# Optimization experiments

Hardware: AMD Instinct MI355X
Metric: run time of the kernel (lower is better)

The kernel has to match this reference:

```python
"""Two layers of a bidirectional hybrid encoder trunk with parallel head groups.

Each layer: adaLN modulation of a parameter-free LayerNorm of the stream by a
per-sequence conditioning vector c; ONE combined input projection whose columns
are partitioned into
  group A (chunked spatial-gating MLP, gMLP style, 8 channel groups x 128),
  group B (2-D neighbourhood attention over the 64-wide token grid, 16 heads x 64),
each with its own SiLU gate path (Mamba-style widening); the gated group outputs
are concatenated and passed through ONE output projection; then DeepNorm
post-LayerNorm: x <- LN(alpha * x + (1 + gate_c) * y).

Inputs:  x (BATCH, SEQ, D_MODEL), c (BATCH, D_MODEL), per-layer weights stacked on a
leading DEPTH axis.  Output: (BATCH, SEQ, D_MODEL).
"""
import jax, jax.numpy as jnp
from jax import lax
import numpy as np

D_MODEL = 2048
BATCH = 2
SEQ = 8192
DEPTH = 2

D_MIX = D_MODEL
D_SGU = D_MIX // 2
D_NA = D_MIX - D_SGU
SGU_CHUNK = 128
SGU_GROUP = 128
SGU_GROUPS = D_SGU // SGU_GROUP
NA_HEAD_DIM = 64
NA_HEADS = D_NA // NA_HEAD_DIM
GRID_W = 64
NA_KH_MAX = 8
NA_KW = 16
NA_QC = 16
NA_KC = NA_QC + NA_KW
IN_SPLITS = (D_SGU, 2 * D_SGU, 3 * D_SGU, 3 * D_SGU + D_NA, 3 * D_SGU + 2 * D_NA, 3 * D_SGU + 3 * D_NA)
D_IN = 3 * D_SGU + 4 * D_NA
DEEPNORM_ALPHA = (2 * DEPTH) ** 0.25
DEEPNORM_BETA = (8 * DEPTH) ** -0.25
ADA_SCALE = 0.1
LN_EPS = 1e-5


def _layernorm(x, g=None, b=None):
    xf = x.astype(jnp.float32)
    mu = jnp.mean(xf, axis=-1, keepdims=True)
    var = jnp.mean(jnp.square(xf - mu), axis=-1, keepdims=True)
    y = (xf - mu) * lax.rsqrt(var + LN_EPS)
    if g is not None:
        y = y * g.astype(jnp.float32) + b.astype(jnp.float32)
    return y.astype(x.dtype)


def _spatial_gating(u, v, z, norm_g, norm_b, w_s, b_s):
    """u * (W_s LN(v) + b) * silu(z), W_s mixing the 128 positions of each chunk, per channel group."""
    B, T, _ = u.shape
    n_chunks = T // SGU_CHUNK
    vg = v.reshape(B, T, SGU_GROUPS, SGU_GROUP)
    vg = _layernorm(vg, norm_g.reshape(SGU_GROUPS, SGU_GROUP), norm_b.reshape(SGU_GROUPS, SGU_GROUP))
    vc = vg.reshape(B, n_chunks, SGU_CHUNK, SGU_GROUPS, SGU_GROUP)
    sv = jnp.einsum('gpq,bnqgc->bnpgc', w_s, vc) + b_s.T[None, None, :, :, None]
    return u * sv.reshape(B, T, D_SGU) * jax.nn.silu(z)


def _na_tables(rows):
    """Static index tables for the clamped 2-D neighbourhood (numpy, from static shapes)."""
    kh = min(NA_KH_MAX, rows)
    r = np.arange(rows)
    row_start = np.clip(r - kh // 2, 0, rows - kh)
    row_bias_idx = row_start[:, None] + np.arange(kh)[None, :] - r[:, None] + NA_KH_MAX - 1
    ncb = GRID_W // NA_QC
    qc0 = np.arange(ncb) * NA_QC
    band_start = np.clip(qc0 - NA_KW // 2, 0, GRID_W - NA_KC)
    band_cols = band_start[:, None] + np.arange(NA_KC)[None, :]
    q_cols = qc0[:, None] + np.arange(NA_QC)[None, :]
    win_start = np.clip(q_cols - NA_KW // 2, 0, GRID_W - NA_KW)
    col_valid = ((band_cols[:, None, :] >= win_start[:, :, None])
                 & (band_cols[:, None, :] < win_start[:, :, None] + NA_KW))
    col_bias_idx = np.clip(band_cols[:, None, :] - q_cols[:, :, None] + NA_KW - 1, 0, 2 * NA_KW - 2)
    return (kh, row_start.astype(np.int32), row_bias_idx.astype(np.int32),
            band_cols.astype(np.int32), col_valid, col_bias_idx.astype(np.int32))


def _neighbourhood_attention(q, k, v, rpb):
    """q, k, v: (B, T, H, dh); each query attends to its clamped kh x NA_KW grid window."""
    B, T, H, dh = q.shape
    rows = T // GRID_W
    kh, row_start, row_bias_idx, band_cols, col_valid, col_bias_idx = _na_tables(rows)
    ncb = GRID_W // NA_QC
    to_grid = lambda a: a.reshape(B, rows, GRID_W, H, dh).transpose(0, 3, 1, 2, 4)
    kg, vg = to_grid(k), to_grid(v)
    q_rows = to_grid(q).reshape(B, H, rows, ncb, NA_QC, dh).transpose(2, 0, 1, 3, 4, 5)
    valid = jnp.asarray(col_valid)[None, None, :, :, None, :]
    col_bias_idx = jnp.asarray(col_bias_idx)[:, :, None, :]
    band_cols = jnp.asarray(band_cols)
    scale = dh ** -0.5

    def one_row(args):
        q_r, rs, rbi = args
        k_r = lax.dynamic_slice_in_dim(kg, rs, kh, axis=2)
        v_r = lax.dynamic_slice_in_dim(vg, rs, kh, axis=2)
        k_b = jnp.take(k_r, band_cols, axis=3)
        v_b = jnp.take(v_r, band_cols, axis=3)
        s = jnp.einsum('bhcqd,bhicxd->bhcqix', q_r, k_b).astype(jnp.float32) * scale
        bias = rpb[:, rbi[None, None, :, None], col_bias_idx]
        s = jnp.where(valid, s + bias[None].astype(jnp.float32), -1e30)
        p = jax.nn.softmax(s.reshape(B, H, ncb, NA_QC, kh * NA_KC), axis=-1)
        p = p.reshape(s.shape).astype(v.dtype)
        return jnp.einsum('bhcqix,bhicxd->bhcqd', p, v_b)

    out = lax.map(one_row, (q_rows, jnp.asarray(row_start), jnp.asarray(row_bias_idx)))
    out = out.reshape(rows, B, H, GRID_W, dh).transpose(1, 0, 3, 2, 4)
    return out.reshape(B, T, H * dh)


def setup_inputs(seed: int = 0) -> dict:
    key = jax.random.key(seed)
    ks = jax.random.split(key, 14)
    f32 = jnp.float32
    n = lambda k, s: jax.random.normal(k, s, f32)
    return {
        "x": n(ks[0], (BATCH, SEQ, D_MODEL)),
        "c": n(ks[1], (BATCH, D_MODEL)),
        "w_ada": n(ks[2], (DEPTH, D_MODEL, 3 * D_MODEL)) * (D_MODEL ** -0.5) * ADA_SCALE,
        "b_ada": n(ks[3], (DEPTH, 3 * D_MODEL)) * 0.01,
        "w_in": n(ks[4], (DEPTH, D_MODEL, D_IN)) * (D_MODEL ** -0.5),
        "sgu_norm_g": 1.0 + 0.02 * n(ks[5], (DEPTH, D_SGU)),
        "sgu_norm_b": 0.02 * n(ks[6], (DEPTH, D_SGU)),
        "w_spatial": n(ks[7], (DEPTH, SGU_GROUPS, SGU_CHUNK, SGU_CHUNK)) * (SGU_CHUNK ** -0.5),
        "b_spatial": 1.0 + 0.02 * n(ks[8], (DEPTH, SGU_GROUPS, SGU_CHUNK)),
        "rpb": 0.1 * n(ks[9], (DEPTH, NA_HEADS, 2 * NA_KH_MAX - 1, 2 * NA_KW - 1)),
        "w_out": n(ks[10], (DEPTH, D_MIX, D_MODEL)) * (D_MIX ** -0.5) * DEEPNORM_BETA,
        "ln_g": 1.0 + 0.02 * n(ks[11], (DEPTH, D_MODEL)),
        "ln_b": 0.02 * n(ks[12], (DEPTH, D_MODEL)),
    }


def reference(x, c, w_ada, b_ada, w_in, sgu_norm_g, sgu_norm_b, w_spatial, b_spatial, rpb, w_out, ln_g, ln_b):
    B, T, _ = x.shape
    for l in range(DEPTH):
        mod = jax.nn.silu(c) @ w_ada[l] + b_ada[l]
        shift, scale, gate = jnp.split(mod[:, None, :], 3, axis=-1)
        h = _layernorm(x) * (1.0 + scale) + shift
        proj = h @ w_in[l]
        u, v, z_a, q, k, v_b, z_b = jnp.split(proj, IN_SPLITS, axis=-1)
        y_a = _spatial_gating(jax.nn.gelu(u, approximate=False), jax.nn.gelu(v, approximate=False), z_a,
                              sgu_norm_g[l], sgu_norm_b[l], w_spatial[l], b_spatial[l])
        hs = (B, T, NA_HEADS, NA_HEAD_DIM)
        y_b = _neighbourhood_attention(q.reshape(hs), k.reshape(hs), v_b.reshape(hs), rpb[l]) * jax.nn.silu(z_b)
        y = jnp.concatenate([y_a, y_b], axis=-1) @ w_out[l]
        x = _layernorm(DEEPNORM_ALPHA * x + (1.0 + gate) * y, ln_g[l], ln_b[l])
    return x
```

## Files before the change

kernel.hip:

```cpp
#include <hip/hip_runtime.h>
#include <cstdio>
#include <cstdint>

#ifndef MK_N_LAUNCHES
#define MK_N_LAUNCHES 1
#endif

#define LAS __attribute__((address_space(3)))
#define GAS __attribute__((address_space(1)))
typedef unsigned short bf16_t;
typedef short bf16x8 __attribute__((ext_vector_type(8)));
typedef float f32x4 __attribute__((ext_vector_type(4)));
typedef float f32x2 __attribute__((ext_vector_type(2)));
typedef unsigned u32x4 __attribute__((ext_vector_type(4)));
typedef unsigned u32x2 __attribute__((ext_vector_type(2)));

constexpr int BATCH = 2, T = 8192, D = 2048, M = BATCH * T, DIN = 7168, DS = 1024, NG = 8, NH = 16, DEPTH = 2;
constexpr int NMOD = 3 * D;
constexpr float LN_EPS = 1e-5f;
constexpr float DN_ALPHA = 1.4142135623730951f;

typedef __bf16 bf16v2 __attribute__((ext_vector_type(2)));
__device__ __forceinline__ unsigned cvt_pk_bf16(float lo, float hi) { const f32x2 v = {lo, hi}; const bf16v2 r = __builtin_convertvector(v, bf16v2); return __builtin_bit_cast(unsigned, r); }
__device__ __forceinline__ float bf_lo(unsigned w) { return __builtin_bit_cast(float, w << 16); }
// ... 133 lines not shown
#define PG8_SA(b, h) (((b) * 2 + (h)) * HTB)
#define PG8_SB(b, h) ((4 + (b) * 2 + (h)) * HTB)
#define PG8_STAGE(bufoff, gbase, voff) do { _Pragma("unroll") for (int _i = 0; _i < 2; ++_i) \
        __builtin_amdgcn_global_load_lds((const unsigned*)((const char*)(gbase) + (voff)[_i]), (LAS unsigned*)(lds + (bufoff) + ldsw + _i * 8192), 16, 0, 0); } while (0)
#define PG8_LDA(dst, b, h) do { _Pragma("unroll") for (int m = 0; m < 4; ++m) _Pragma("unroll") for (int k = 0; k < 2; ++k) dst[m][k] = *(const LAS bf16x8*)(lds + PG8_SA(b, h) + aoff + m * 2048 + k * 1024); } while (0)
#define PG8_LDB(dst, b, h) do { _Pragma("unroll") for (int n = 0; n < 2; ++n) _Pragma("unroll") for (int k = 0; k < 2; ++k) dst[n][k] = *(const LAS bf16x8*)(lds + PG8_SB(b, h) + boff + n * 2048 + k * 1024); } while (0)
#define PG8_MMA(ai, bj, At, Bt) do { __builtin_amdgcn_sched_barrier(0); _Pragma("unroll") for (int m = 0; m < 4; ++m) _Pragma("unroll") for (int n = 0; n < 2; ++n) _Pragma("unroll") for (int k = 0; k < 2; ++k) \
        acc[ai][bj][m][n] = __builtin_amdgcn_mfma_f32_16x16x32_bf16(Bt[n][k], At[m][k], acc[ai][bj][m][n], 0, 0, 0); __builtin_amdgcn_sched_barrier(0); } while (0)
#define PG8_WAIT_V(n) asm volatile("s_waitcnt vmcnt(" #n ")" ::: "memory")
#define PG8_WAIT_L(n) asm volatile("s_waitcnt lgkmcnt(" #n ")" ::: "memory")
#define PG8_BAR __builtin_amdgcn_s_barrier()
#define PG8_SCHED __builtin_amdgcn_sched_barrier(0)
#define PG8_UA(u) ((const char*)((u).kind ? g.A1 : g.A0) + (size_t)(u).pm * tstep)
#define PG8_UB(u) ((const char*)((u).kind ? g.B1 : g.B0) + (size_t)(u).pn * tstep)
    Unit cur, nxt; int ui = 0;
    if (!S.next(0, cur)) return;
    f32x4 acc[2][2][4][2];
#pragma unroll
    for (int a = 0; a < 2; ++a)
#pragma unroll
        for (int b = 0; b < 2; ++b)
#pragma unroll
            for (int m = 0; m < 4; ++m)
#pragma unroll
                for (int n = 0; n < 2; ++n) acc[a][b][m][n] = (f32x4){0.f, 0.f, 0.f, 0.f};
    bf16x8 At[4][2], B0[2][2], B1[2][2];
    const char* cA = PG8_UA(cur); const char* cB = PG8_UB(cur);
    PG8_STAGE(PG8_SB(0, 0), cB, voffB); PG8_STAGE(PG8_SB(0, 1), cB + hstep, voffB); PG8_STAGE(PG8_SA(0, 0), cA, voffA); PG8_STAGE(PG8_SA(0, 1), cA + hstep, voffA);
    if (wr == 1) PG8_BAR;
    PG8_WAIT_V(2); PG8_BAR;
    PG8_STAGE(PG8_SB(1, 0), cB + kstep, voffB); PG8_STAGE(PG8_SA(1, 0), cA + kstep, voffA); PG8_STAGE(PG8_SB(1, 1), cB + hstep + kstep, voffB);
    PG8_WAIT_V(6); PG8_BAR;
    for (;;) {
        const bool has_next = S.next(ui + 1, nxt);
        const char* nA = has_next ? PG8_UA(nxt) : cA; const char* nB = has_next ? PG8_UB(nxt) : cB;
        for (int t = 0; t < nt; t += 2) {
            const bool last = (t == nt - 2);
            const char* a1 = cA + (size_t)(t + 1) * kstep;
            const char* a2 = last ? nA : cA + (size_t)(t + 2) * kstep; const char* b2 = last ? nB : cB + (size_t)(t + 2) * kstep;
            const char* a3 = a2 + kstep; const char* b3 = b2 + kstep;
            PG8_LDB(B0, 0, 0); PG8_LDB(B1, 0, 1); PG8_SCHED; PG8_LDA(At, 0, 0); PG8_STAGE(PG8_SA(1, 1), a1 + hstep, voffA);
            PG8_WAIT_V(8); PG8_WAIT_L(0); PG8_BAR; PG8_MMA(0, 0, At, B0); PG8_MMA(0, 1, At, B1); PG8_BAR; PG8_SCHED;
            PG8_LDA(At, 0, 1); PG8_STAGE(PG8_SB(0, 0), b2, voffB); PG8_STAGE(PG8_SB(0, 1), b2 + hstep, voffB); PG8_STAGE(PG8_SA(0, 0), a2, voffA);
            PG8_WAIT_V(8); PG8_WAIT_L(0); PG8_BAR; PG8_MMA(1, 0, At, B0); PG8_MMA(1, 1, At, B1); PG8_BAR; PG8_SCHED;
            PG8_LDB(B0, 1, 0); PG8_LDB(B1, 1, 1); PG8_SCHED; PG8_LDA(At, 1, 0); PG8_STAGE(PG8_SA(0, 1), a2 + hstep, voffA);
            PG8_WAIT_V(8); PG8_WAIT_L(0); PG8_BAR; PG8_MMA(0, 0, At, B0); PG8_MMA(0, 1, At, B1); PG8_BAR; PG8_SCHED;
            PG8_LDA(At, 1, 1); PG8_STAGE(PG8_SB(1, 0), b3, voffB); PG8_STAGE(PG8_SB(1, 1), b3 + hstep, voffB); PG8_STAGE(PG8_SA(1, 0), a3, voffA);
            PG8_WAIT_V(8); PG8_WAIT_L(0); PG8_BAR; PG8_MMA(1, 0, At, B0); PG8_MMA(1, 1, At, B1); PG8_BAR; PG8_SCHED;
        }
        if (wr == 0) PG8_BAR;
        E(acc, cur, wr, wc, fr, fq);
        if (!has_next) break;
#pragma unroll
        for (int a = 0; a < 2; ++a)
#pragma unroll
            for (int b = 0; b < 2; ++b)
#pragma unroll
                for (int m = 0; m < 4; ++m)
#pragma unroll
                    for (int n = 0; n < 2; ++n) acc[a][b][m][n] = (f32x4){0.f, 0.f, 0.f, 0.f};
        cur = nxt; cA = nA; cB = nB; ++ui;
        if (wr == 1) PG8_BAR;
    }
    PG8_WAIT_V(0);
    PG8_BAR;
#undef PG8_SA
#undef PG8_SB
#undef PG8_STAGE
#undef PG8_LDA
#undef PG8_LDB
#undef PG8_MMA
#undef PG8_WAIT_V
#undef PG8_WAIT_L
#undef PG8_BAR
#undef PG8_SCHED
#undef PG8_UA
#undef PG8_UB
}
}

constexpr size_t MiB = 1u << 20;
constexpr size_t WS_CTL = 0, CTL_ZERO_BYTES = 64 * 1024;
constexpr size_t WS_MOD = 1 * MiB;
constexpr size_t WS_WSB = 1 * MiB + 512 * 1024;
constexpr size_t WS_WIN = 2 * MiB;
constexpr size_t WS_WOUT = 58 * MiB;
constexpr size_t WS_H = 80 * MiB;
constexpr size_t WS_GA = 144 * MiB, WS_VG = 176 * MiB, WS_Q = 208 * MiB, WS_K = 240 * MiB, WS_ZB = 272 * MiB, WS_VT = 304 * MiB;
constexpr size_t WS_Y = 144 * MiB;
constexpr size_t WS_Y0 = 336 * MiB;
constexpr size_t WS_END = 400 * MiB;
static_assert(WS_K - WS_Q == (size_t)M * DS * 2 && WS_ZB - WS_K == (size_t)M * DS * 2, "EpiProj indexes Q|K|ZB as one array");
static_assert((4096 + 3 * 3456) * 4 <= 64 * 1024, "control words inside the memset region");
constexpr int CW_BAR = 4096, CW_HANDOFF = 64;

constexpr int RING_BYTES = 131072, LDS_BYTES = 163840, LDSCTL_OFF = LDS_BYTES - 1024, MISC_OFF = LDSCTL_OFF + 320;

typedef GAS unsigned gu32;
#define RLX_AGENT __ATOMIC_RELAXED, __HIP_MEMORY_SCOPE_AGENT
#define LDS_WAIT() asm volatile("s_waitcnt lgkmcnt(0)" ::: "memory")

#define XB_TMO      128
#define XB_XCNT(j)  (256  + 64 * (j))
#define XB_XSUB(j)  (1280 + 64 * (j))
#define XB_XGEN(j)  (2304 + 64 * (j))
#define XB_TOP      3328
#define XB_TOPGEN   3392
#define XCD_BAR_WORDS 3456
#define XB_SPIN_CAP (1u << 18)
__device__ __forceinline__ unsigned xb_ld(unsigned* p)              { return __hip_atomic_load(p, __ATOMIC_RELAXED, __HIP_MEMORY_SCOPE_AGENT); }
__device__ __forceinline__ unsigned xb_add(unsigned* p, unsigned v) { return __hip_atomic_fetch_add(p, v, __ATOMIC_RELAXED, __HIP_MEMORY_SCOPE_AGENT); }
__device__ __forceinline__ unsigned xb_xcc_id() { return (unsigned)__builtin_amdgcn_s_getreg((3 << 11) | 20) & 0xFu; }
#define XB_SPIN(cond, bar) do { unsigned _sp = 0; while (cond) { __builtin_amdgcn_s_sleep(1); \
    if ((++_sp & 255u) == 0u) { if (xb_ld(&(bar)[XB_TMO])) break; if (_sp > XB_SPIN_CAP) { atomicAdd(&(bar)[XB_TMO], 1u); break; } } } } while (0)
struct XcdBarrier { unsigned* bar; unsigned x; volatile LAS unsigned* st; unsigned expect; };
__device__ __forceinline__ XcdBarrier xcd_barrier_post(unsigned* bar, volatile LAS unsigned* st, unsigned expect) {
    XcdBarrier b; b.bar = bar; b.x = xb_xcc_id(); b.st = st; b.expect = expect;
    if (threadIdx.x == 0) (void)xb_add(&bar[XB_XCNT(b.x)], 1u);
    return b;
}
__device__ __forceinline__ void xcd_barrier_complete(unsigned* bar, unsigned x, unsigned G, unsigned& nloc, unsigned& nx) {
    unsigned sum, cnt, mine, sp = 0u;
    for (;;) {
        sum = 0u; cnt = 0u; mine = 0u;
#pragma unroll
        for (unsigned j = 0; j < 16; ++j) { const unsigned c = xb_ld(&bar[XB_XCNT(j)]); sum += c; cnt += (c > 0u) ? 1u : 0u; mine = (j == x) ? c : mine; }
        if (sum == G) break;
        __builtin_amdgcn_s_sleep(1);
        if ((++sp & 255u) == 0u) { if (xb_ld(&bar[XB_TMO])) break; if (sp > XB_SPIN_CAP) { atomicAdd(&bar[XB_TMO], 1u); break; } }
    }
    nloc = mine > 0u ? mine : 1u; nx = cnt > 0u ? cnt : 1u;
}
__device__ __forceinline__ void xcd_barrier(const XcdBarrier& b) {
    asm volatile("s_waitcnt vmcnt(0)" ::: "memory");
    __syncthreads();
    if (threadIdx.x == 0) {
        unsigned* bar = b.bar;
        __builtin_amdgcn_s_waitcnt(0);
        unsigned nloc = b.st[0], nx = b.st[1];
        if (nloc == 0u) { xcd_barrier_complete(bar, b.x, b.expect, nloc, nx); b.st[0] = nloc; b.st[1] = nx; }
        const unsigned old = xb_add(&bar[XB_XSUB(b.x)], 1u);
        const unsigned gen = old / nloc;
        if (old + 1u == (gen + 1u) * nloc) {
            __builtin_amdgcn_fence(__ATOMIC_RELEASE, "agent");
            asm volatile("s_waitcnt vmcnt(0)" ::: "memory");
            const unsigned og = xb_add(&bar[XB_TOP], 1u);
            const unsigned tg = og / nx;
            if (og + 1u == (tg + 1u) * nx) xb_add(&bar[XB_TOPGEN], 1u);
            else XB_SPIN(xb_ld(&bar[XB_TOPGEN]) == tg, bar);
            __builtin_amdgcn_fence(__ATOMIC_ACQUIRE, "agent");
            xb_add(&bar[XB_XGEN(b.x)], 1u);
            asm volatile("s_waitcnt vmcnt(0)" ::: "memory");
        } else {
            XB_SPIN(xb_ld(&bar[XB_XGEN(b.x)]) == gen, bar);
            __builtin_amdgcn_fence(__ATOMIC_ACQUIRE, "agent");
            asm volatile("s_waitcnt vmcnt(0)" ::: "memory");
        }
    }
    __syncthreads();
}

struct Frame {
    LAS unsigned char* lds;
    int tid, lane, wave, vcu, G;
};

#define DPP_ADD(v, ctrl) ((v) + __builtin_bit_cast(float, __builtin_amdgcn_update_dpp(0, __builtin_bit_cast(int, (v)), (ctrl), 0xf, 0xf, true)))
__device__ __forceinline__ float wave_sum(float v) {
    v = DPP_ADD(v, 0xB1);
    v = DPP_ADD(v, 0x4E);
    v = DPP_ADD(v, 0x141);
    v = DPP_ADD(v, 0x140);
    const int vi = __builtin_bit_cast(int, v);
    const float r0 = __builtin_bit_cast(float, __builtin_amdgcn_readlane(vi, 0)), r1 = __builtin_bit_cast(float, __builtin_amdgcn_readlane(vi, 16));
    const float r2 = __builtin_bit_cast(float, __builtin_amdgcn_readlane(vi, 32)), r3 = __builtin_bit_cast(float, __builtin_amdgcn_readlane(vi, 48));
    return (r0 + r1) + (r2 + r3);
}

__device__ __forceinline__ void p0_transpose_item(const float* W, int N, bf16_t* WT, int K, int k0, int n0, int drow0, LAS float* scr, int lane) {
#pragma unroll 8
    for (int i = 0; i < 32; ++i) { const int kk = 2 * i + (lane >> 5); scr[kk * 33 + (lane & 31)] = __builtin_nontemporal_load(W + (size_t)(k0 + kk) * N + n0 + (lane & 31)); }
    LDS_WAIT(); asm volatile("" ::: "memory");
    const int c = lane & 7;
#pragma unroll
    for (int j = 0; j < 4; ++j) { const int n = (lane >> 3) + 8 * j; const LAS float* s = scr + (8 * c) * 33 + n;
        u32x4 o; o.x = cvt_pk_bf16(s[0 * 33], s[1 * 33]); o.y = cvt_pk_bf16(s[2 * 33], s[3 * 33]); o.z = cvt_pk_bf16(s[4 * 33], s[5 * 33]); o.w = cvt_pk_bf16(s[6 * 33], s[7 * 33]);
        *(u32x4*)(WT + (size_t)(drow0 + n) * K + k0 + 8 * c) = o; }
    LDS_WAIT(); asm volatile("" ::: "memory");
}
__device__ __forceinline__ int win_dest_row(int n0) {
    const int s = n0 >> 10, ch = n0 & 1023;
    switch (s) {
        case 0: return 256 * (ch >> 7) + (ch & 127);
        case 1: return 5120 + ch;
        case 2: return 256 * (ch >> 7) + 128 + (ch & 127);
        case 3: return 2048 + ch;
        case 4: return 3072 + ch;
        case 5: return 6144 + ch;
        default: return 4096 + ch;
    }
}
__device__ __forceinline__ void p0_weights(const Frame& F, const float* w_in, const float* w_out, bf16_t* WIN, bf16_t* WOUT, int l, int gw, int NGW) {
    LAS float* scr = (LAS float*)(F.lds + F.wave * 16384);
    constexpr int I_IN = (D / 64) * (DIN / 32), I_OUT = (D / 64) * (D / 32), I_L = I_IN + I_OUT;
    for (int it = gw; it < I_L; it += NGW) {
        int r = it;
        if (r < I_IN) { const int kb = r / (DIN / 32), nb = r % (DIN / 32);
            p0_transpose_item(w_in + (size_t)l * D * DIN, DIN, WIN + (size_t)l * DIN * D, D, 64 * kb, 32 * nb, win_dest_row(32 * nb), scr, F.lane); }
        else { r -= I_IN; const int kb = r / (D / 32), nb = r % (D / 32);
            p0_transpose_item(w_out + (size_t)l * D * D, D, WOUT + (size_t)l * D * D, D, 64 * kb, 32 * nb, 32 * nb, scr, F.lane); }
    }
}
__device__ __forceinline__ void p0_prologue(const Frame& F, const float* c_in, const float* w_ada, const float* b_ada, const float* w_in, const float* w_out, const float* w_sp,
                                            float* MOD, bf16_t* WIN, bf16_t* WOUT, bf16_t* WSB) {
    LAS float* sc = (LAS float*)F.lds;
    LAS float* red = (LAS float*)(F.lds + 16384);
    constexpr int NCH = 48, NIT = NMOD / NCH;
    for (int it = F.vcu; it < DEPTH * NIT; it += F.G) {
        for (int i = F.tid; i < BATCH * D; i += 512) sc[i] = silu_f(c_in[i]);
        __syncthreads();
        const int l = it / NIT, n0 = (it % NIT) * NCH;
        const int ln = F.lane < NCH ? F.lane : NCH - 1;
        const float* W = w_ada + (size_t)l * D * NMOD + n0 + ln;
        const int k0 = F.wave * 256;
        float a0 = 0.f, a1 = 0.f;
#pragma unroll 16
        for (int k = 0; k < 256; ++k) { const float w = __builtin_nontemporal_load(W + (size_t)(k0 + k) * NMOD); a0 += sc[k0 + k] * w; a1 += sc[D + k0 + k] * w; }
        red[(F.wave * 2 + 0) * 64 + F.lane] = a0; red[(F.wave * 2 + 1) * 64 + F.lane] = a1;
        __syncthreads();
        if (F.tid < 128 && (F.tid & 63) < NCH) { const int b = F.tid >> 6, lc = F.tid & 63; float s = 0.f;
#pragma unroll
            for (int w = 0; w < 8; ++w) s += red[(w * 2 + b) * 64 + lc];
            MOD[(size_t)(l * BATCH + b) * NMOD + n0 + lc] = s + b_ada[(size_t)l * NMOD + n0 + lc]; }
        __syncthreads();
    }
    p0_weights(F, w_in, w_out, WIN, WOUT, 0, F.vcu * 8 + F.wave, F.G * 8);
    const int gw = F.vcu * 8 + F.wave, NGW = F.G * 8;
    for (int i = (gw * 64 + F.lane) * 4; i < DEPTH * NG * 128 * 128; i += NGW * 64 * 4) { const f32x4 v = *(const f32x4*)(w_sp + i); u32x2 o; o.x = cvt_pk_bf16(v[0], v[1]); o.y = cvt_pk_bf16(v[2], v[3]); *(u32x2*)(WSB + i) = o; }
}

struct LnStage { const bf16_t* y; const float* g; const float* b; };
__device__ __forceinline__ void ln_row_norm(f32x4 (&v)[8], float& rstd) {
    float s = 0.f;
#pragma unroll
    for (int j = 0; j < 8; ++j) s += (v[j][0] + v[j][1]) + (v[j][2] + v[j][3]);
    const float mean = wave_sum(s) * (1.f / D); float s2 = 0.f;
#pragma unroll
    for (int j = 0; j < 8; ++j) { v[j] = v[j] - mean; s2 += (v[j][0] * v[j][0] + v[j][1] * v[j][1]) + (v[j][2] * v[j][2] + v[j][3] * v[j][3]); }
    rstd = __builtin_amdgcn_rsqf(wave_sum(s2) * (1.f / D) + LN_EPS);
}
__device__ __forceinline__ void ln_phase(const Frame& F, const float* src, const LnStage sa, const LnStage sb, float* xout, bool has_h, const float* modn, bf16_t* H) {
    LAS float* tga = (LAS float*)F.lds;
    LAS float* tba = tga + D; LAS float* tgb = tba + D; LAS float* tbb = tgb + D; LAS float* ts = tbb + D; LAS float* th = ts + D;
    for (int rb = F.vcu; rb < M / 64; rb += F.G) {
        const int bat = (rb * 64) / T;
        __syncthreads();
        for (int i = F.tid; i < D; i += 512) {
            if (sa.y) { tga[i] = sa.g[i]; tba[i] = sa.b[i]; }
            if (sb.y) { tgb[i] = sb.g[i]; tbb[i] = sb.b[i]; }
            if (has_h) { th[i] = modn[(size_t)bat * NMOD + i]; ts[i] = 1.0f + modn[(size_t)bat * NMOD + D + i]; }
        }
        __syncthreads();
        for (int i = 0; i < 8; ++i) {
            const size_t row = (size_t)rb * 64 + F.wave * 8 + i;
            const f32x4* xr = (const f32x4*)(src + row * D) + F.lane;
            f32x4 v[8]; u32x2 ya[8], yb[8];
#pragma unroll
            for (int j = 0; j < 8; ++j) v[j] = __builtin_nontemporal_load(xr + 64 * j);
            if (sa.y) { const u32x2* yr = (const u32x2*)(sa.y + row * D) + F.lane;
#pragma unroll
                for (int j = 0; j < 8; ++j) ya[j] = yr[64 * j]; }
            if (sb.y) { const u32x2* yr = (const u32x2*)(sb.y + row * D) + F.lane;
#pragma unroll
                for (int j = 0; j < 8; ++j) yb[j] = yr[64 * j]; }
            if (sa.y) {
#pragma unroll
                for (int j = 0; j < 8; ++j) v[j] = v[j] * DN_ALPHA + (f32x4){bf_lo(ya[j].x), bf_hi(ya[j].x), bf_lo(ya[j].y), bf_hi(ya[j].y)};
                float rstd; ln_row_norm(v, rstd);
#pragma unroll
                for (int j = 0; j < 8; ++j) v[j] = v[j] * rstd * *(const LAS f32x4*)(tga + 4 * F.lane + 256 * j) + *(const LAS f32x4*)(tba + 4 * F.lane + 256 * j);
            }
            if (sb.y) {
#pragma unroll
                for (int j = 0; j < 8; ++j) v[j] = v[j] * DN_ALPHA + (f32x4){bf_lo(yb[j].x), bf_hi(yb[j].x), bf_lo(yb[j].y), bf_hi(yb[j].y)};
                float rstd; ln_row_norm(v, rstd);
#pragma unroll
                for (int j = 0; j < 8; ++j) v[j] = v[j] * rstd * *(const LAS f32x4*)(tgb + 4 * F.lane + 256 * j) + *(const LAS f32x4*)(tbb + 4 * F.lane + 256 * j);
            }
            if (xout) { f32x4* xo = (f32x4*)(xout + row * D) + F.lane;
#pragma unroll
                for (int j = 0; j < 8; ++j) __builtin_nontemporal_store(v[j], xo + 64 * j); }
            if (has_h) {
                float rstd; ln_row_norm(v, rstd);
                u32x2* ho = (u32x2*)(H + row * D) + F.lane;
#pragma unroll
                for (int j = 0; j < 8; ++j) { const f32x4 o = v[j] * rstd * *(const LAS f32x4*)(ts + 4 * F.lane + 256 * j) + *(const LAS f32x4*)(th + 4 * F.lane + 256 * j);
                    u32x2 w; w.x = cvt_pk_bf16(o[0], o[1]); w.y = cvt_pk_bf16(o[2], o[3]); ho[64 * j] = w; }
            }
        }
    }
    __syncthreads();
}

constexpr int SG_LDP = 136;
constexpr int SG_W_OFF = 0, SG_VT_OFF = 34816, SG_GY_OFF = 69632, SG_RED_OFF = 104448, SG_STAT_OFF = SG_RED_OFF + 8192;
__device__ __forceinline__ void sgu_phase(const Frame& F, int l, const float* sgu_g, const float* sgu_b, const float* b_sp, const bf16_t* WSB, const bf16_t* VGT, const bf16_t* GA, bf16_t* YC) {
    LAS bf16_t* wl = (LAS bf16_t*)(F.lds + SG_W_OFF);
    LAS bf16_t* vt = (LAS bf16_t*)(F.lds + SG_VT_OFF);
    LAS bf16_t* gy = (LAS bf16_t*)(F.lds + SG_GY_OFF);
    LAS float* red = (LAS float*)(F.lds + SG_RED_OFF);
    LAS float* stat = (LAS float*)(F.lds + SG_STAT_OFF);
    const int fr = F.lane & 15, fq = F.lane >> 4;
    const int chunk = F.tid & 15, rq = F.tid >> 4;
    const int hG = F.G / 2, hf = F.vcu / hG, vl = F.vcu % hG, nitems = NG * (T / 128);
    const int per = (nitems + hG - 1) / hG;
    int g_loaded = -1;
    for (int ii = 0; ii < per; ++ii) {
        const int s = vl * per + ii; if (s >= nitems) break;
        const int g = s / (T / 128), bn = hf * (T / 128) + s % (T / 128);
        const size_t m0 = (size_t)bn * 128;
        __syncthreads();
        if (g != g_loaded) {
            const bf16_t* Wg = WSB + ((size_t)l * NG + g) * 128 * 128;
            u32x4 wv[4];
#pragma unroll
            for (int j = 0; j < 4; ++j) wv[j] = *(const u32x4*)(Wg + (rq + 32 * j) * 128 + 8 * chunk);
#pragma unroll
            for (int j = 0; j < 4; ++j) *(LAS u32x4*)(wl + (rq + 32 * j) * SG_LDP + 8 * chunk) = wv[j];
            g_loaded = g;
        }
        u32x4 vw[4];
#pragma unroll
        for (int j = 0; j < 4; ++j) vw[j] = *(const u32x4*)(VGT + ((size_t)bn * DS + g * 128 + rq + 32 * j) * 128 + 8 * chunk);
        { u32x4 gv[4];
#pragma unroll
            for (int j = 0; j < 4; ++j) gv[j] = *(const u32x4*)(GA + (m0 + rq + 32 * j) * DS + g * 128 + 8 * chunk);
#pragma unroll
            for (int j = 0; j < 4; ++j) *(LAS u32x4*)(gy + (rq + 32 * j) * SG_LDP + 8 * chunk) = gv[j]; }
        float gam[4], bet[4];
#pragma unroll
        for (int j = 0; j < 4; ++j) { gam[j] = sgu_g[(size_t)l * DS + g * 128 + rq + 32 * j]; bet[j] = sgu_b[(size_t)l * DS + g * 128 + rq + 32 * j]; }
        float x[4][8], s1[8], s2[8];
#pragma unroll
        for (int j = 0; j < 4; ++j) { x[j][0] = bf_lo(vw[j].x); x[j][1] = bf_hi(vw[j].x); x[j][2] = bf_lo(vw[j].y); x[j][3] = bf_hi(vw[j].y); x[j][4] = bf_lo(vw[j].z); x[j][5] = bf_hi(vw[j].z); x[j][6] = bf_lo(vw[j].w); x[j][7] = bf_hi(vw[j].w); }
#pragma unroll
        for (int e = 0; e < 8; ++e) { s1[e] = (x[0][e] + x[1][e]) + (x[2][e] + x[3][e]); s2[e] = (x[0][e] * x[0][e] + x[1][e] * x[1][e]) + (x[2][e] * x[2][e] + x[3][e] * x[3][e]);
            s1[e] += __shfl_xor(s1[e], 16); s1[e] += __shfl_xor(s1[e], 32); s2[e] += __shfl_xor(s2[e], 16); s2[e] += __shfl_xor(s2[e], 32); }
        if (fq == 0) {
            *(LAS f32x4*)(red + (F.wave * 2 + 0) * 128 + 8 * chunk) = (f32x4){s1[0], s1[1], s1[2], s1[3]}; *(LAS f32x4*)(red + (F.wave * 2 + 0) * 128 + 8 * chunk + 4) = (f32x4){s1[4], s1[5], s1[6], s1[7]};
            *(LAS f32x4*)(red + (F.wave * 2 + 1) * 128 + 8 * chunk) = (f32x4){s2[0], s2[1], s2[2], s2[3]}; *(LAS f32x4*)(red + (F.wave * 2 + 1) * 128 + 8 * chunk + 4) = (f32x4){s2[4], s2[5], s2[6], s2[7]};
        }
        __syncthreads();
        if (F.tid < 128) { float a1 = 0.f, a2 = 0.f;
#pragma unroll
            for (int w = 0; w < 8; ++w) { a1 += red[(w * 2 + 0) * 128 + F.tid]; a2 += red[(w * 2 + 1) * 128 + F.tid]; }
            const float mean = a1 * (1.f / 128.f); const float var = fmaxf(a2 * (1.f / 128.f) - mean * mean, 0.f);
            stat[2 * F.tid] = mean; stat[2 * F.tid + 1] = __builtin_amdgcn_rsqf(var + LN_EPS); }
        __syncthreads();
        {
            float mu[8], rs[8];
#pragma unroll
            for (int e = 0; e < 8; e += 2) { const f32x4 st4 = *(const LAS f32x4*)(stat + 2 * (8 * chunk + e)); mu[e] = st4[0]; rs[e] = st4[1]; mu[e + 1] = st4[2]; rs[e + 1] = st4[3]; }
#pragma unroll
            for (int j = 0; j < 4; ++j) { u32x4 o;
                o.x = cvt_pk_bf16((x[j][0] - mu[0]) * rs[0] * gam[j] + bet[j], (x[j][1] - mu[1]) * rs[1] * gam[j] + bet[j]);
                o.y = cvt_pk_bf16((x[j][2] - mu[2]) * rs[2] * gam[j] + bet[j], (x[j][3] - mu[3]) * rs[3] * gam[j] + bet[j]);
                o.z = cvt_pk_bf16((x[j][4] - mu[4]) * rs[4] * gam[j] + bet[j], (x[j][5] - mu[5]) * rs[5] * gam[j] + bet[j]);
                o.w = cvt_pk_bf16((x[j][6] - mu[6]) * rs[6] * gam[j] + bet[j], (x[j][7] - mu[7]) * rs[7] * gam[j] + bet[j]);
                *(LAS u32x4*)(vt + (rq + 32 * j) * SG_LDP + 8 * chunk) = o; }
        }
        __syncthreads();
        {
            bf16x8 af[4];
#pragma unroll
            for (int ks = 0; ks < 4; ++ks) af[ks] = *(const LAS bf16x8*)(vt + (16 * F.wave + fr) * SG_LDP + 32 * ks + 8 * fq);
#pragma unroll
            for (int nt = 0; nt < 8; ++nt) {
                f32x4 acc = {0.f, 0.f, 0.f, 0.f};
#pragma unroll
                for (int ks = 0; ks < 4; ++ks) { const bf16x8 bfrag = *(const LAS bf16x8*)(wl + (16 * nt + fr) * SG_LDP + 32 * ks + 8 * fq);
                    acc = __builtin_amdgcn_mfma_f32_16x16x32_bf16(af[ks], bfrag, acc, 0, 0, 0); }
                const int p = 16 * nt + fr;
                const float bs = b_sp[((size_t)l * NG + g) * 128 + p];
                LAS u32x2* gp = (LAS u32x2*)(gy + p * SG_LDP + 16 * F.wave + 4 * fq);
                const u32x2 gaw = *gp;
                u32x2 o; o.x = cvt_pk_bf16(bf_lo(gaw.x) * (acc[0] + bs), bf_hi(gaw.x) * (acc[1] + bs)); o.y = cvt_pk_bf16(bf_lo(gaw.y) * (acc[2] + bs), bf_hi(gaw.y) * (acc[3] + bs));
                *gp = o;
            }
        }
        __syncthreads();
#pragma unroll
        for (int j = 0; j < 4; ++j) { const int p = rq + 32 * j; *(u32x4*)(YC + (m0 + p) * D + g * 128 + 8 * chunk) = *(const LAS u32x4*)(gy + p * SG_LDP + 8 * chunk); }
    }
    __syncthreads();
}

struct AttnPtrs { const float* rpb; const bf16_t *Qb, *Kb, *VT, *ZB; bf16_t* YC; };
constexpr int AK_OFF = 0, AV_OFF = 73728, ATT_BIAS_OFF = 147456;
static_assert(ATT_BIAS_OFF + 15 * 32 * 4 <= LDSCTL_OFF, "attention LDS map");
static_assert(DEPTH == 2, "the LN phases chain exactly two DeepNorm stages");
__device__ __forceinline__ int kswz(int key) { return ((key >> 1) & 1) | (((key >> 3) & 3) << 1); }
__device__ __forceinline__ int rstart(int r) { return min(max(r - 4, 0), 120); }
__device__ __forceinline__ void attn_phase(const Frame& F, const AttnPtrs& P, int l) {
    const int fr = F.lane & 15, fq = F.lane >> 4, cb = F.wave & 3, rsel = F.wave >> 2;
    const int bs = min(max(16 * cb - 8, 0), 32);
    const int qcol = 16 * cb + fr;
    const int wst = min(max(qcol - 8, 0), 48);
    int ci[2][4];
#pragma unroll
    for (int X = 0; X < 2; ++X)
#pragma unroll
        for (int e = 0; e < 4; ++e) { const int kc = bs + 8 * fq + 4 * X + e; ci[X][e] = ((kc >= wst) && (kc < wst + 16)) ? min(max(kc - qcol + 15, 0), 30) : 31; }
    int koff[2][2];
#pragma unroll
    for (int X = 0; X < 2; ++X) { const int key = bs + 8 * (fr >> 2) + 4 * X + (fr & 3);
#pragma unroll
        for (int ks = 0; ks < 2; ++ks) koff[X][ks] = key * 128 + (((ks * 4 + fq) ^ kswz(key)) << 4); }
    const int voff = (((bs >> 3) + fq) * 64 + fr) * 16;
    const int kwr = (F.tid >> 3) * 128 + (((F.tid & 7) ^ kswz(F.tid >> 3)) << 4);
    const LAS float* rp = (const LAS float*)(F.lds + ATT_BIAS_OFF);
    for (int item = F.vcu; item < BATCH * NH * 8; item += F.G) {
        const int bh = item >> 3, r0 = 16 * (item & 7), b = bh >> 4, h = bh & 15;
        const size_t hb = (size_t)bh * T;
        const bf16_t* Kg = P.Kb + hb * 64 + F.tid * 8;
        const bf16_t* Vg = P.VT + hb * 64 + F.tid * 8;
        bf16_t* yb = P.YC + ((size_t)b * T + qcol) * D + DS + h * 64 + 4 * fq;
        __syncthreads();
        for (int i = F.tid; i < 15 * 32; i += 512) ((LAS float*)(F.lds + ATT_BIAS_OFF))[i] = (i & 31) == 31 ? -1.0e30f : P.rpb[((size_t)l * NH + h) * 15 * 31 + (i >> 5) * 31 + (i & 31)] * 1.4426950408889634f;
        { const int lo = rstart(r0), hi = rstart(r0 + 1) + 8;
            u32x4 kv[9], vv[9];
#pragma unroll
            for (int i = 0; i < 9; ++i) { const int kr = min(lo + i, T / 64 - 1); kv[i] = *(const u32x4*)(Kg + (size_t)kr * 4096); vv[i] = *(const u32x4*)(Vg + (size_t)kr * 4096); }
#pragma unroll
            for (int i = 0; i < 9; ++i) if (lo + i < hi) { const int slot = (lo + i) % 9;
                *(LAS u32x4*)(F.lds + AK_OFF + slot * 8192 + kwr) = kv[i]; *(LAS u32x4*)(F.lds + AV_OFF + slot * 8192 + F.tid * 16) = vv[i]; } }
        bf16x8 qf[2]; u32x2 zw[4];
        { const size_t tk = hb + (r0 + rsel) * 64 + qcol;
#pragma unroll
            for (int ks = 0; ks < 2; ++ks) qf[ks] = *(const bf16x8*)(P.Qb + tk * 64 + 32 * ks + 8 * fq);
#pragma unroll
            for (int d = 0; d < 4; ++d) zw[d] = *(const u32x2*)(P.ZB + tk * 64 + 16 * d + 4 * fq); }
        u32x2 yw[4];
        __syncthreads();
        for (int st = 0; st < 8; ++st) {
            const int ra = r0 + 2 * st, r = ra + rsel, rs = rstart(r);
            if (st > 0) {
#pragma unroll
                for (int d = 0; d < 4; ++d) *(u32x2*)(yb + (size_t)(r - 2) * 64 * D + 16 * d) = yw[d]; }
            const int nlo = rstart(ra + 1) + 8, nhi = (st < 7) ? rstart(ra + 3) + 7 : -1;
            const int kr0 = min(nlo, T / 64 - 1), kr1 = min(nlo + 1, T / 64 - 1);
            const u32x4 pk0 = *(const u32x4*)(Kg + (size_t)kr0 * 4096), pv0 = *(const u32x4*)(Vg + (size_t)kr0 * 4096);
            const u32x4 pk1 = *(const u32x4*)(Kg + (size_t)kr1 * 4096), pv1 = *(const u32x4*)(Vg + (size_t)kr1 * 4096);
            const size_t tkn = hb + min(r + 2, T / 64 - 1) * 64 + qcol;
            bf16x8 qn[2]; u32x2 zn[4];
#pragma unroll
            for (int ks = 0; ks < 2; ++ks) qn[ks] = *(const bf16x8*)(P.Qb + tkn * 64 + 32 * ks + 8 * fq);
#pragma unroll
            for (int d = 0; d < 4; ++d) zn[d] = *(const u32x2*)(P.ZB + tkn * 64 + 16 * d + 4 * fq);
            float s[8][2][4];
            float mx = -3.0e38f;
#pragma unroll
            for (int i = 0; i < 8; ++i) {
                const LAS float* rpi = rp + (rs + i - r + 7) * 32;
                const LAS unsigned char* kb = F.lds + AK_OFF + ((rs + i) % 9) * 8192;
#pragma unroll
                for (int X = 0; X < 2; ++X) {
                    f32x4 c = {rpi[ci[X][0]], rpi[ci[X][1]], rpi[ci[X][2]], rpi[ci[X][3]]};
#pragma unroll
                    for (int ks = 0; ks < 2; ++ks) c = __builtin_amdgcn_mfma_f32_16x16x32_bf16(*(const LAS bf16x8*)(kb + koff[X][ks]), qf[ks], c, 0, 0, 0);
                    s[i][X][0] = c[0]; s[i][X][1] = c[1]; s[i][X][2] = c[2]; s[i][X][3] = c[3];
                    mx = fmaxf(fmaxf(mx, c[0]), c[1]); mx = fmaxf(fmaxf(mx, c[2]), c[3]);
                }
            }
            mx = fmaxf(mx, __shfl_xor(mx, 16)); mx = fmaxf(mx, __shfl_xor(mx, 32));
#pragma unroll
            for (int i = 0; i < 8; ++i)
#pragma unroll
                for (int X = 0; X < 2; ++X)
#pragma unroll
                    for (int e = 0; e < 4; ++e) s[i][X][e] = __builtin_amdgcn_exp2f(s[i][X][e] - mx);
            f32x4 o[4], osum = {0.f, 0.f, 0.f, 0.f};
#pragma unroll
            for (int d = 0; d < 4; ++d) o[d] = (f32x4){0.f, 0.f, 0.f, 0.f};
            const bf16x8 ones = {0x3F80, 0x3F80, 0x3F80, 0x3F80, 0x3F80, 0x3F80, 0x3F80, 0x3F80};
#pragma unroll
            for (int i = 0; i < 8; ++i) {
                union { u32x4 u; bf16x8 v; } pb;
                pb.u.x = cvt_pk_bf16(s[i][0][0], s[i][0][1]); pb.u.y = cvt_pk_bf16(s[i][0][2], s[i][0][3]); pb.u.z = cvt_pk_bf16(s[i][1][0], s[i][1][1]); pb.u.w = cvt_pk_bf16(s[i][1][2], s[i][1][3]);
                const LAS unsigned char* vb = F.lds + AV_OFF + ((rs + i) % 9) * 8192 + voff;
#pragma unroll
                for (int d = 0; d < 4; ++d) o[d] = __builtin_amdgcn_mfma_f32_16x16x32_bf16(*(const LAS bf16x8*)(vb + d * 256), pb.v, o[d], 0, 0, 0);
                osum = __builtin_amdgcn_mfma_f32_16x16x32_bf16(ones, pb.v, osum, 0, 0, 0);
            }
            const float sum = osum[0];
            const float inv = 1.0f / sum;
#pragma unroll
            for (int d = 0; d < 4; ++d) {
                yw[d].x = cvt_pk_bf16(o[d][0] * inv * bf_lo(zw[d].x), o[d][1] * inv * bf_hi(zw[d].x)); yw[d].y = cvt_pk_bf16(o[d][2] * inv * bf_lo(zw[d].y), o[d][3] * inv * bf_hi(zw[d].y)); }
            __syncthreads();
            if (nlo <= nhi) { const int slot = nlo % 9; *(LAS u32x4*)(F.lds + AK_OFF + slot * 8192 + kwr) = pk0; *(LAS u32x4*)(F.lds + AV_OFF + slot * 8192 + F.tid * 16) = pv0; }
            if (nlo + 1 <= nhi) { const int slot = (nlo + 1) % 9; *(LAS u32x4*)(F.lds + AK_OFF + slot * 8192 + kwr) = pk1; *(LAS u32x4*)(F.lds + AV_OFF + slot * 8192 + F.tid * 16) = pv1; }
            __syncthreads();
            qf[0] = qn[0]; qf[1] = qn[1];
#pragma unroll
            for (int d = 0; d < 4; ++d) zw[d] = zn[d];
        }
#pragma unroll
        for (int d = 0; d < 4; ++d) *(u32x2*)(yb + (size_t)(r0 + 14 + rsel) * 64 * D + 16 * d) = yw[d];
    }
    __syncthreads();
}

struct Args { const float* in[13]; float* out; unsigned char* ws; int ph_lo, ph_hi; };
constexpr int N_PHASES = 2 + 4 * DEPTH;

typedef const __attribute__((address_space(4))) Args* ArgsP;
__device__ __forceinline__ ArgsP fresh_args() { ArgsP p = (ArgsP)__builtin_amdgcn_kernarg_segment_ptr(); asm volatile("" : "+s"(p)); return p; }
#ifndef MK_MASK
#define MK_MASK 63
#endif
#ifndef MK_REP
#define MK_REP 0
#endif
__global__ void __launch_bounds__(512, 2) mk_fwd(Args args) {
    extern __shared__ __attribute__((aligned(16))) unsigned char lds[];
    { LAS unsigned* z = (LAS unsigned*)((LAS unsigned char*)lds + LDSCTL_OFF); for (int u = threadIdx.x; u < (LDS_BYTES - LDSCTL_OFF) / 4; u += 512) z[u] = 0u; }
    __syncthreads();
    const int lo = args.ph_lo, hi = args.ph_hi;
    const unsigned half_ = ((blockIdx.x & 7u) >> 2) & 1u;
    XcdBarrier bar, barh; bar.bar = (unsigned*)(args.ws + WS_CTL) + CW_BAR; bar.x = 0; bar.st = nullptr; bar.expect = gridDim.x; barh = bar;
    if (hi - lo > 1) {
        bar = xcd_barrier_post((unsigned*)(args.ws + WS_CTL) + CW_BAR, (volatile LAS unsigned*)((LAS unsigned char*)lds + MISC_OFF) + 8, gridDim.x);
        barh = xcd_barrier_post((unsigned*)(args.ws + WS_CTL) + CW_BAR + (1 + half_) * XCD_BAR_WORDS, (volatile LAS unsigned*)((LAS unsigned char*)lds + MISC_OFF) + 10, gridDim.x / 2);
    }
    const bool split_ok = (gridDim.x % 16) == 0;

    for (int ph = lo; ph < hi; ++ph) {
      const int kind_ = ph == 0 ? 1 : (ph == 1 ? 2 : (((ph - 2) & 3) == 0 ? 4 : (((ph - 2) & 3) == 1 ? 64 : (((ph - 2) & 3) == 2 ? 32 : 2))));
      const int nrep_ = (MK_REP & kind_) ? 2 : 1;
      for (int rep_ = 0; rep_ < nrep_; ++rep_) {
        ArgsP ap = fresh_args();
        unsigned char* ws = ap->ws;
        int tid_ = threadIdx.x, bx = blockIdx.x, G_ = gridDim.x;
        asm volatile("" : "+v"(tid_)); asm volatile("" : "+s"(bx), "+s"(G_));
        Frame F; F.lds = (LAS unsigned char*)lds; F.tid = tid_; F.lane = tid_ & 63; F.wave = __builtin_amdgcn_readfirstlane(tid_ >> 6);
        F.G = G_; F.vcu = (G_ % 8 == 0) ? (bx % 8) * (G_ / 8) + bx / 8 : bx;
        if (ph == 0) {
            if (MK_MASK & 1) p0_prologue(F, ap->in[1], ap->in[2], ap->in[3], ap->in[4], ap->in[10], ap->in[7], (float*)(ws + WS_MOD), (bf16_t*)(ws + WS_WIN), (bf16_t*)(ws + WS_WOUT), (bf16_t*)(ws + WS_WSB));
        } else if (ph == 1) {
            if (split_ok && half_ == 1u) {
                __syncthreads();
                p0_weights(F, ap->in[4], ap->in[10], (bf16_t*)(ws + WS_WIN), (bf16_t*)(ws + WS_WOUT), 1, (F.vcu - F.G / 2) * 8 + F.wave, (F.G / 2) * 8);
                __syncthreads();
            } else if (!split_ok) { __syncthreads(); p0_weights(F, ap->in[4], ap->in[10], (bf16_t*)(ws + WS_WIN), (bf16_t*)(ws + WS_WOUT), 1, F.vcu * 8 + F.wave, F.G * 8); __syncthreads(); }
            if (MK_MASK & 2) ln_phase(F, ap->in[0], LnStage{nullptr, nullptr, nullptr}, LnStage{nullptr, nullptr, nullptr}, nullptr, true, (const float*)(ws + WS_MOD), (bf16_t*)(ws + WS_H));
        } else {
            const int l = (ph - 2) >> 2, k = (ph - 2) & 3;
            if (k == 0) { if (MK_MASK & 4) {
                const bf16_t* H = (const bf16_t*)(ws + WS_H); const bf16_t* W = (const bf16_t*)(ws + WS_WIN) + (size_t)l * DIN * D;
                pg8::Gemm g{H, W, W + (size_t)5120 * D, H, D};
                pg8::ProjOrder S; S.init(F.G, bx);
                pg8::EpiProj E{(bf16_t*)(ws + WS_GA), (bf16_t*)(ws + WS_VG), (bf16_t*)(ws + WS_Q), (bf16_t*)(ws + WS_VT)};
                pg8::gemm_phase<pg8::EpiProj, pg8::ProjOrder>(F.lds, F.tid, g, S, E); }
            } else if (k == 1) {
                for (int q_ = 0; q_ < ((MK_REP & 8) ? 2 : 1); ++q_) if (MK_MASK & 8) sgu_phase(F, l, ap->in[5], ap->in[6], ap->in[8], (const bf16_t*)(ws + WS_WSB), (const bf16_t*)(ws + WS_VG), (const bf16_t*)(ws + WS_GA), (bf16_t*)(ws + WS_H));
                for (int q_ = 0; q_ < ((MK_REP & 16) ? 2 : 1); ++q_) if (MK_MASK & 16) { const AttnPtrs P{ap->in[9], (const bf16_t*)(ws + WS_Q), (const bf16_t*)(ws + WS_K), (const bf16_t*)(ws + WS_VT), (const bf16_t*)(ws + WS_ZB), (bf16_t*)(ws + WS_H)};
                    attn_phase(F, P, l); }
            } else if (k == 2) { if (MK_MASK & 32) {
                pg8::Gemm g{(const bf16_t*)(ws + WS_H), (const bf16_t*)(ws + WS_WOUT) + (size_t)l * D * D, nullptr, nullptr, D};
                pg8::StaticOrder S; S.init(M, D, F.G, bx);
                LAS float* g1 = (LAS float*)(F.lds + pg8::STAGE_BYTES);
                { const float* gsrc = (const float*)(ws + WS_MOD) + (size_t)l * BATCH * NMOD + 2 * D;
                  for (int i = F.tid; i < BATCH * D / 4; i += 512) { const int b = i / (D / 4), c4 = i % (D / 4); *(LAS f32x4*)(g1 + b * D + c4 * 4) = *(const f32x4*)(gsrc + (size_t)b * NMOD + c4 * 4) + 1.0f; }
                  __syncthreads(); }
                pg8::EpiOut E{g1, (bf16_t*)(ws + (l == 0 ? WS_Y0 : WS_Y))};
                pg8::gemm_phase<pg8::EpiOut, pg8::StaticOrder>(F.lds, F.tid, g, S, E); }
            } else {
                const LnStage s0{(const bf16_t*)(ws + WS_Y0), ap->in[11], ap->in[12]};
                if (l == 0) { if (MK_MASK & 2) ln_phase(F, ap->in[0], s0, LnStage{nullptr, nullptr, nullptr}, nullptr, true, (const float*)(ws + WS_MOD) + (size_t)BATCH * NMOD, (bf16_t*)(ws + WS_H)); }
                else { const LnStage s1{(const bf16_t*)(ws + WS_Y), ap->in[11] + D, ap->in[12] + D};
                    if (MK_MASK & 2) ln_phase(F, ap->in[0], s0, s1, ap->out, false, nullptr, nullptr); }
            }
        }
        if (ph + 1 < hi || rep_ + 1 < nrep_) {
            if (ph == 0 || !split_ok) xcd_barrier(bar);
            else {
                if (ph == 5 && half_ == 0u && threadIdx.x == 0) {
                    unsigned* hc = (unsigned*)(ws + WS_CTL) + CW_HANDOFF; unsigned sp = 0;
                    while (xb_ld(hc) < gridDim.x / 2) { __builtin_amdgcn_s_sleep(2); if (++sp > (1u << 22)) break; }
                }
                xcd_barrier(barh);
                if (ph == 1 && half_ == 1u && threadIdx.x == 0 && rep_ == 0) xb_add((unsigned*)(ws + WS_CTL) + CW_HANDOFF, 1u);
            }
        }
      }
    }
}

extern "C" void kernel_launch(void* const* d_in, const int* in_sizes, int n_in, void* d_out, int out_size, void* d_ws, size_t ws_size, hipStream_t stream) {
    static int grid = 0;
    if (grid == 0) {
        if (n_in != 13 || out_size != M * D || ws_size < WS_END) { fprintf(stderr, "kernel_launch: unexpected shapes (n_in %d, out %d, ws %zu)\n", n_in, out_size, ws_size); grid = -1; return; }
        int dev = 0, cus = 0, per_cu = 0;
        if (hipGetDevice(&dev) != hipSuccess || hipDeviceGetAttribute(&cus, hipDeviceAttributeMultiprocessorCount, dev) != hipSuccess) { grid = -1; return; }
        if (hipFuncSetAttribute((const void*)mk_fwd, hipFuncAttributeMaxDynamicSharedMemorySize, LDS_BYTES) != hipSuccess) { fprintf(stderr, "kernel_launch: hipFuncSetAttribute failed\n"); grid = -1; return; }
        if (hipOccupancyMaxActiveBlocksPerMultiprocessor(&per_cu, (const void*)mk_fwd, 512, LDS_BYTES) != hipSuccess || per_cu < 1) { fprintf(stderr, "kernel_launch: occupancy query reports %d blocks per CU\n", per_cu); per_cu = 1; }
        (void)hipGetLastError();
        grid = cus;
    }
    if (grid < 0) return;
    (void)hipMemsetAsync((char*)d_ws + WS_CTL, 0, CTL_ZERO_BYTES, stream);
    Args a{};
    for (int i = 0; i < 13; ++i) a.in[i] = (const float*)d_in[i];
    a.out = (float*)d_out; a.ws = (unsigned char*)d_ws;
    if (MK_N_LAUNCHES == 1) { a.ph_lo = 0; a.ph_hi = N_PHASES; hipLaunchKernelGGL(mk_fwd, dim3(grid), dim3(512), LDS_BYTES, stream, a); }
    else { for (int p = 0; p < N_PHASES; ++p) { a.ph_lo = p; a.ph_hi = p + 1; hipLaunchKernelGGL(mk_fwd, dim3(grid), dim3(512), LDS_BYTES, stream, a); } }
}
```

Measured before the change: 1.254 ms.

## Prefetch next SGU chunk into registers and use LDS-only barriers

Restructures the spatial-gating phase loop so the V and gate tiles for the next chunk are loaded into registers while the current chunk is normalised and multiplied, hiding global-load latency behind compute. The loop is split into an outer per-group loop that loads the spatial weight, LN gamma/beta and bias once per group, and an inner per-chunk loop. __syncthreads is replaced with a barrier that waits only on LDS counters, so outstanding global prefetches are not drained at each barrier. This raises register pressure, which could lower occupancy or cause spills.

```diff
diff --git a/kernel.hip b/kernel.hip
--- a/kernel.hip
+++ b/kernel.hip
@@ -459,6 +459,7 @@
     __syncthreads();
 }
 
+__device__ __forceinline__ void lds_sync() { asm volatile("s_waitcnt lgkmcnt(0)" ::: "memory"); __builtin_amdgcn_s_barrier(); asm volatile("" ::: "memory"); }
 constexpr int SG_LDP = 136;
 constexpr int SG_W_OFF = 0, SG_VT_OFF = 34816, SG_GY_OFF = 69632, SG_RED_OFF = 104448, SG_STAT_OFF = SG_RED_OFF + 8192;
 __device__ __forceinline__ void sgu_phase(const Frame& F, int l, const float* sgu_g, const float* sgu_b, const float* b_sp, const bf16_t* WSB, const bf16_t* VGT, const bf16_t* GA, bf16_t* YC) {
@@ -471,35 +472,40 @@
     const int chunk = F.tid & 15, rq = F.tid >> 4;
     const int hG = F.G / 2, hf = F.vcu / hG, vl = F.vcu % hG, nitems = NG * (T / 128);
     const int per = (nitems + hG - 1) / hG;
-    int g_loaded = -1;
-    for (int ii = 0; ii < per; ++ii) {
-        const int s = vl * per + ii; if (s >= nitems) break;
-        const int g = s / (T / 128), bn = hf * (T / 128) + s % (T / 128);
-        const size_t m0 = (size_t)bn * 128;
-        __syncthreads();
-        if (g != g_loaded) {
+    u32x4 vw[4], gv[4];
+    float gam[4], bet[4], bsv[8];
+    { const int sc = min(vl * per, nitems - 1), g = sc / (T / 128), bn = hf * (T / 128) + sc % (T / 128);
+#pragma unroll
+      for (int j = 0; j < 4; ++j) { vw[j] = *(const u32x4*)(VGT + ((size_t)bn * DS + g * 128 + rq + 32 * j) * 128 + 8 * chunk); gv[j] = *(const u32x4*)(GA + ((size_t)bn * 128 + rq + 32 * j) * DS + g * 128 + 8 * chunk); } }
+    for (int ii = 0; ii < per;) {
+      const int s_run = vl * per + ii; if (s_run >= nitems) break;
+      const int g = s_run / (T / 128);
+      lds_sync();
+      {
             const bf16_t* Wg = WSB + ((size_t)l * NG + g) * 128 * 128;
             u32x4 wv[4];
 #pragma unroll
             for (int j = 0; j < 4; ++j) wv[j] = *(const u32x4*)(Wg + (rq + 32 * j) * 128 + 8 * chunk);
 #pragma unroll
+            for (int j = 0; j < 4; ++j) { gam[j] = sgu_g[(size_t)l * DS + g * 128 + rq + 32 * j]; bet[j] = sgu_b[(size_t)l * DS + g * 128 + rq + 32 * j]; }
+#pragma unroll
+            for (int nt = 0; nt < 8; ++nt) bsv[nt] = b_sp[((size_t)l * NG + g) * 128 + 16 * nt + fr];
+#pragma unroll
             for (int j = 0; j < 4; ++j) *(LAS u32x4*)(wl + (rq + 32 * j) * SG_LDP + 8 * chunk) = wv[j];
-            g_loaded = g;
-        }
-        u32x4 vw[4];
-#pragma unroll
-        for (int j = 0; j < 4; ++j) vw[j] = *(const u32x4*)(VGT + ((size_t)bn * DS + g * 128 + rq + 32 * j) * 128 + 8 * chunk);
-        { u32x4 gv[4];
-#pragma unroll
-            for (int j = 0; j < 4; ++j) gv[j] = *(const u32x4*)(GA + (m0 + rq + 32 * j) * DS + g * 128 + 8 * chunk);
-#pragma unroll
-            for (int j = 0; j < 4; ++j) *(LAS u32x4*)(gy + (rq + 32 * j) * SG_LDP + 8 * chunk) = gv[j]; }
-        float gam[4], bet[4];
-#pragma unroll
-        for (int j = 0; j < 4; ++j) { gam[j] = sgu_g[(size_t)l * DS + g * 128 + rq + 32 * j]; bet[j] = sgu_b[(size_t)l * DS + g * 128 + rq + 32 * j]; }
+      }
+      for (bool first = true; ii < per; ++ii, first = false) {
+        const int s = vl * per + ii; if (s >= nitems || s / (T / 128) != g) break;
+        const int bn = hf * (T / 128) + s % (T / 128);
+        const size_t m0 = (size_t)bn * 128;
+        if (!first) lds_sync();
+#pragma unroll
+        for (int j = 0; j < 4; ++j) *(LAS u32x4*)(gy + (rq + 32 * j) * SG_LDP + 8 * chunk) = gv[j];
         float x[4][8], s1[8], s2[8];
 #pragma unroll
         for (int j = 0; j < 4; ++j) { x[j][0] = bf_lo(vw[j].x); x[j][1] = bf_hi(vw[j].x); x[j][2] = bf_lo(vw[j].y); x[j][3] = bf_hi(vw[j].y); x[j][4] = bf_lo(vw[j].z); x[j][5] = bf_hi(vw[j].z); x[j][6] = bf_lo(vw[j].w); x[j][7] = bf_hi(vw[j].w); }
+        { const int sn = (ii + 1 < per && s + 1 < nitems) ? s + 1 : s, gn = sn / (T / 128), bnn = hf * (T / 128) + sn % (T / 128);
+#pragma unroll
+          for (int j = 0; j < 4; ++j) { vw[j] = *(const u32x4*)(VGT + ((size_t)bnn * DS + gn * 128 + rq + 32 * j) * 128 + 8 * chunk); gv[j] = *(const u32x4*)(GA + ((size_t)bnn * 128 + rq + 32 * j) * DS + gn * 128 + 8 * chunk); } }
 #pragma unroll
         for (int e = 0; e < 8; ++e) { s1[e] = (x[0][e] + x[1][e]) + (x[2][e] + x[3][e]); s2[e] = (x[0][e] * x[0][e] + x[1][e] * x[1][e]) + (x[2][e] * x[2][e] + x[3][e] * x[3][e]);
             s1[e] += __shfl_xor(s1[e], 16); s1[e] += __shfl_xor(s1[e], 32); s2[e] += __shfl_xor(s2[e], 16); s2[e] += __shfl_xor(s2[e], 32); }
@@ -507,13 +513,13 @@
             *(LAS f32x4*)(red + (F.wave * 2 + 0) * 128 + 8 * chunk) = (f32x4){s1[0], s1[1], s1[2], s1[3]}; *(LAS f32x4*)(red + (F.wave * 2 + 0) * 128 + 8 * chunk + 4) = (f32x4){s1[4], s1[5], s1[6], s1[7]};
             *(LAS f32x4*)(red + (F.wave * 2 + 1) * 128 + 8 * chunk) = (f32x4){s2[0], s2[1], s2[2], s2[3]}; *(LAS f32x4*)(red + (F.wave * 2 + 1) * 128 + 8 * chunk + 4) = (f32x4){s2[4], s2[5], s2[6], s2[7]};
         }
-        __syncthreads();
+        lds_sync();
         if (F.tid < 128) { float a1 = 0.f, a2 = 0.f;
 #pragma unroll
             for (int w = 0; w < 8; ++w) { a1 += red[(w * 2 + 0) * 128 + F.tid]; a2 += red[(w * 2 + 1) * 128 + F.tid]; }
             const float mean = a1 * (1.f / 128.f); const float var = fmaxf(a2 * (1.f / 128.f) - mean * mean, 0.f);
             stat[2 * F.tid] = mean; stat[2 * F.tid + 1] = __builtin_amdgcn_rsqf(var + LN_EPS); }
-        __syncthreads();
+        lds_sync();
         {
             float mu[8], rs[8];
 #pragma unroll
@@ -526,7 +532,7 @@
                 o.w = cvt_pk_bf16((x[j][6] - mu[6]) * rs[6] * gam[j] + bet[j], (x[j][7] - mu[7]) * rs[7] * gam[j] + bet[j]);
                 *(LAS u32x4*)(vt + (rq + 32 * j) * SG_LDP + 8 * chunk) = o; }
         }
-        __syncthreads();
+        lds_sync();
         {
             bf16x8 af[4];
 #pragma unroll
@@ -538,16 +544,17 @@
                 for (int ks = 0; ks < 4; ++ks) { const bf16x8 bfrag = *(const LAS bf16x8*)(wl + (16 * nt + fr) * SG_LDP + 32 * ks + 8 * fq);
                     acc = __builtin_amdgcn_mfma_f32_16x16x32_bf16(af[ks], bfrag, acc, 0, 0, 0); }
                 const int p = 16 * nt + fr;
-                const float bs = b_sp[((size_t)l * NG + g) * 128 + p];
+                const float bs = bsv[nt];
                 LAS u32x2* gp = (LAS u32x2*)(gy + p * SG_LDP + 16 * F.wave + 4 * fq);
                 const u32x2 gaw = *gp;
                 u32x2 o; o.x = cvt_pk_bf16(bf_lo(gaw.x) * (acc[0] + bs), bf_hi(gaw.x) * (acc[1] + bs)); o.y = cvt_pk_bf16(bf_lo(gaw.y) * (acc[2] + bs), bf_hi(gaw.y) * (acc[3] + bs));
                 *gp = o;
             }
         }
-        __syncthreads();
+        lds_sync();
 #pragma unroll
         for (int j = 0; j < 4; ++j) { const int p = rq + 32 * j; *(u32x4*)(YC + (m0 + p) * D + g * 128 + 8 * chunk) = *(const LAS u32x4*)(gy + p * SG_LDP + 8 * chunk); }
+      }
     }
     __syncthreads();
 }
```

After: 1.248 ms. Within noise of the previous version (-0.5%).
